# Performance work log

Hardware: AMD Instinct MI355X
Metric: run time of the kernel (lower is better)

Reference implementation:

```python
import math
import jax, jax.numpy as jnp
from jax import lax
import numpy as np

D_MODEL = 1024
BATCH = 4
SEQ = 8192
DEPTH = 2

GRID_W = 64
CTX_LEN = 256
HEAD_DIM = 64
N_HEADS = D_MODEL // HEAD_DIM
HEADS_A = N_HEADS // 2
HEADS_B = N_HEADS - HEADS_A
GQA_GROUP = 4
KV_A = HEADS_A // GQA_GROUP
KV_B = HEADS_B // GQA_GROUP
WINDOW = 128
Q_BLOCK = 128
HEADS_C = D_MODEL // (2 * HEAD_DIM)
FFN_HIDDEN = ((8 * D_MODEL // 3 + 255) // 256) * 256
ROPE_THETA = 10000.0
EPS = 1e-6
NEG_INF = -1e30
N_EVEN = (DEPTH + 1) // 2
N_ODD = DEPTH // 2
EVEN_IN = (HEADS_A + 2 * KV_A + HEADS_B + 2 * KV_B) * HEAD_DIM
EVEN_OUT = (HEADS_A + HEADS_B) * HEAD_DIM
ODD_IN = 3 * 2 * HEADS_C * HEAD_DIM
ODD_OUT = HEADS_C * 2 * HEAD_DIM


def _rms(x, w):
    xf = x.astype(jnp.float32)
    y = xf * lax.rsqrt(jnp.mean(xf * xf, axis=-1, keepdims=True) + EPS)
    return (y * w.astype(jnp.float32)).astype(x.dtype)


def _axial_tables(rows):
    row = jnp.repeat(jnp.arange(rows, dtype=jnp.float32), GRID_W)
    col = jnp.tile(jnp.arange(GRID_W, dtype=jnp.float32), rows)
    n_freq = HEAD_DIM // 4
    inv = ROPE_THETA ** (-jnp.arange(n_freq, dtype=jnp.float32) / n_freq)
    ang = jnp.concatenate([row[:, None] * inv, col[:, None] * inv], axis=-1)
    return jnp.cos(ang), jnp.sin(ang)


def _rope(x, cos, sin):
    n = x.shape[1]
    bshape = (1, n) + (1,) * (x.ndim - 3) + (HEAD_DIM // 2,)
    c = cos.reshape(bshape).astype(x.dtype)
    s = sin.reshape(bshape).astype(x.dtype)
    xp = x.reshape(*x.shape[:-1], HEAD_DIM // 2, 2)
    x0, x1 = xp[..., 0], xp[..., 1]
    return jnp.stack([x0 * c - x1 * s, x0 * s + x1 * c], axis=-1).reshape(x.shape)


def _softmax(s, sink):
    if sink is None:
        return jax.nn.softmax(s, axis=-1)
    m = jnp.maximum(jnp.max(s, axis=-1, keepdims=True), sink)
    p = jnp.exp(s - m)
    return p / (jnp.sum(p, axis=-1, keepdims=True) + jnp.exp(sink - m))


def _to_blocks(q):
    b, n = q.shape[:2]
    return jnp.moveaxis(q.reshape(b, n // Q_BLOCK, Q_BLOCK, *q.shape[2:]), 1, 0)


def _from_blocks(o):
    o = jnp.moveaxis(o, 0, 1)
    return o.reshape(o.shape[0], o.shape[1] * o.shape[2], -1)


def _window_attend(q, k_lat, v_lat, k_ctx, v_ctx, sink):
    n = q.shape[1]
    n_ctx = k_ctx.shape[1]
    span = Q_BLOCK + 2 * WINDOW
    pad = ((0, 0), (WINDOW, WINDOW), (0, 0), (0, 0))
    k_pad = jnp.pad(k_lat, pad)
    v_pad = jnp.pad(v_lat, pad)
    scale = HEAD_DIM ** -0.5
    sink_b = sink.astype(jnp.float32)[None, :, :, None, None]

    def one_block(args):
        qb, i = args
        start = i * Q_BLOCK
        kw = lax.dynamic_slice_in_dim(k_pad, start, span, axis=1)
        vw = lax.dynamic_slice_in_dim(v_pad, start, span, axis=1)
        qpos = start + jnp.arange(Q_BLOCK)
        kpos = start - WINDOW + jnp.arange(span)
        ok = (jnp.abs(qpos[:, None] - kpos[None, :]) <= WINDOW) & (kpos[None, :] >= 0) & (kpos[None, :] < n)
        s_c = jnp.einsum('bqhgd,bkhd->bhgqk', qb, k_ctx).astype(jnp.float32) * scale
        s_w = jnp.einsum('bqhgd,bkhd->bhgqk', qb, kw).astype(jnp.float32) * scale
        s_w = jnp.where(ok, s_w, NEG_INF)
        p = _softmax(jnp.concatenate([s_c, s_w], axis=-1), sink_b).astype(v_lat.dtype)
        return (jnp.einsum('bhgqk,bkhd->bqhgd', p[..., :n_ctx], v_ctx)
                + jnp.einsum('bhgqk,bkhd->bqhgd', p[..., n_ctx:], vw))

    out = lax.map(one_block, (_to_blocks(q), jnp.arange(n // Q_BLOCK)))
    return _from_blocks(out)


def _dense_attend(q, k, v, sink):
    scale = HEAD_DIM ** -0.5
    sink_b = None if sink is None else sink.astype(jnp.float32)[None, :, :, None, None]

    def one_block(qb):
        s = jnp.einsum('bqhgd,bkhd->bhgqk', qb, k).astype(jnp.float32) * scale
        p = _softmax(s, sink_b).astype(v.dtype)
        return jnp.einsum('bhgqk,bkhd->bqhgd', p, v)

    return _from_blocks(lax.map(one_block, _to_blocks(q)))


def _diff_attend(q, k, v, lam):
    scale = HEAD_DIM ** -0.5

    def one_block(qb):
        s = jnp.einsum('bqhad,bkhad->bhaqk', qb, k).astype(jnp.float32) * scale
        p = jax.nn.softmax(s, axis=-1)
        a = (p[:, :, 0] - lam * p[:, :, 1]).astype(v.dtype)
        return jnp.einsum('bhqk,bkhe->bqhe', a, v)

    out = lax.map(one_block, _to_blocks(q))
    out = jnp.moveaxis(out, 0, 1)
    return out.reshape(out.shape[0], out.shape[1] * out.shape[2], *out.shape[3:])


def _even_mixer(hx, hc, w_in, w_out, qn_a, kn_a, qn_b, kn_b, sink_a, cos, sin, with_ctx):
    d = HEAD_DIM
    cuts = [int(v) for v in np.cumsum([HEADS_A * d, KV_A * d, KV_A * d, HEADS_B * d, KV_B * d])]

    def heads(p, use_rope):
        b, n = p.shape[:2]
        qa, ka, va, qb, kb, vb = jnp.split(p, cuts, axis=-1)
        qa = _rms(qa.reshape(b, n, HEADS_A, d), qn_a)
        ka = _rms(ka.reshape(b, n, KV_A, d), kn_a)
        qb = _rms(qb.reshape(b, n, HEADS_B, d), qn_b)
        kb = _rms(kb.reshape(b, n, KV_B, d), kn_b)
        if use_rope:
            qa, ka, qb, kb = _rope(qa, cos, sin), _rope(ka, cos, sin), _rope(qb, cos, sin), _rope(kb, cos, sin)
        return (qa.reshape(b, n, KV_A, GQA_GROUP, d), ka, va.reshape(b, n, KV_A, d),
                qb.reshape(b, n, KV_B, GQA_GROUP, d), kb, vb.reshape(b, n, KV_B, d))

    qa_x, ka_x, va_x, qb_x, kb_x, vb_x = heads(hx @ w_in, True)
    qa_c, ka_c, va_c, qb_c, kb_c, vb_c = heads(hc @ w_in, False)
    sink = sink_a.reshape(KV_A, GQA_GROUP)
    oa_x = _window_attend(qa_x, ka_x, va_x, ka_c, va_c, sink)
    ob_x = _dense_attend(qb_x, jnp.concatenate([kb_c, kb_x], axis=1),
                         jnp.concatenate([vb_c, vb_x], axis=1), None)
    out_x = jnp.concatenate([oa_x, ob_x], axis=-1) @ w_out
    out_c = None
    if with_ctx:
        oa_c = _dense_attend(qa_c, ka_c, va_c, sink)
        ob_c = _dense_attend(qb_c, kb_c, vb_c, None)
        out_c = jnp.concatenate([oa_c, ob_c], axis=-1) @ w_out
    return out_x, out_c


def _odd_mixer(hx, hc, w_in, w_out, qn, kn, lq1, lk1, lq2, lk2, subln_w, lam_init, cos, sin, with_ctx):
    d = HEAD_DIM
    qs = 2 * HEADS_C * d

    def heads(p, use_rope):
        b, n = p.shape[:2]
        q, k, v = jnp.split(p, [qs, 2 * qs], axis=-1)
        q = _rms(q.reshape(b, n, HEADS_C, 2, d), qn)
        k = _rms(k.reshape(b, n, HEADS_C, 2, d), kn)
        if use_rope:
            q, k = _rope(q, cos, sin), _rope(k, cos, sin)
        return q, k, v.reshape(b, n, HEADS_C, 2 * d)

    q_x, k_x, v_x = heads(hx @ w_in, True)
    q_c, k_c, v_c = heads(hc @ w_in, False)
    f32 = jnp.float32
    lam = (jnp.exp(jnp.sum(lq1.astype(f32) * lk1.astype(f32)))
           - jnp.exp(jnp.sum(lq2.astype(f32) * lk2.astype(f32))) + lam_init)

    def finish(o):
        o = _rms(o, subln_w) * (1.0 - lam_init)
        return o.reshape(o.shape[0], o.shape[1], -1) @ w_out

    o_x = _diff_attend(q_x, jnp.concatenate([k_c, k_x], axis=1), jnp.concatenate([v_c, v_x], axis=1), lam)
    out_x = finish(o_x)
    out_c = None
    if with_ctx:
        out_c = finish(_diff_attend(q_c, k_c, v_c, lam))
    return out_x, out_c


def _swiglu(h, w_in, w_out):
    gate, up = jnp.split(h @ w_in, 2, axis=-1)
    return (jax.nn.silu(gate) * up) @ w_out


def setup_inputs(seed: int = 0) -> dict:
    key = jax.random.key(seed)
    ks = jax.random.split(key, 26)
    f32 = jnp.float32

    def nrm(k, shape, s):
        return jax.random.normal(k, shape, f32) * s

    def gain(k, shape):
        return 1.0 + 0.02 * jax.random.normal(k, shape, f32)

    D, F, d = D_MODEL, FFN_HIDDEN, HEAD_DIM
    return {
        "x": nrm(ks[0], (BATCH, SEQ, D), 1.0),
        "c": nrm(ks[1], (BATCH, D), 1.0),
        "ctx": nrm(ks[2], (BATCH, CTX_LEN, D), 1.0),
        "c_ctx": nrm(ks[3], (D,), 1.0),
        "mod_w": nrm(ks[4], (DEPTH, D, 6 * D), 0.5 * D ** -0.5),
        "mod_b": nrm(ks[5], (DEPTH, 6 * D), 0.02),
        "norm_mix_w": gain(ks[6], (DEPTH, D)),
        "norm_ffn_w": gain(ks[7], (DEPTH, D)),
        "ev_w_in": nrm(ks[8], (N_EVEN, D, EVEN_IN), D ** -0.5),
        "ev_w_out": nrm(ks[9], (N_EVEN, EVEN_OUT, D), EVEN_OUT ** -0.5),
        "ev_qn_a": gain(ks[10], (N_EVEN, d)),
        "ev_kn_a": gain(ks[11], (N_EVEN, d)),
        "ev_qn_b": gain(ks[12], (N_EVEN, d)),
        "ev_kn_b": gain(ks[13], (N_EVEN, d)),
        "ev_sink_a": nrm(ks[14], (N_EVEN, HEADS_A), 0.5),
        "od_w_in": nrm(ks[15], (N_ODD, D, ODD_IN), D ** -0.5),
        "od_w_out": nrm(ks[16], (N_ODD, ODD_OUT, D), ODD_OUT ** -0.5),
        "od_qn": gain(ks[17], (N_ODD, d)),
        "od_kn": gain(ks[18], (N_ODD, d)),
        "od_lq1": nrm(ks[19], (N_ODD, d), 0.1),
        "od_lk1": nrm(ks[20], (N_ODD, d), 0.1),
        "od_lq2": nrm(ks[21], (N_ODD, d), 0.1),
        "od_lk2": nrm(ks[22], (N_ODD, d), 0.1),
        "od_subln": gain(ks[23], (N_ODD, 2 * d)),
        "ffn_w_in": nrm(ks[24], (DEPTH, D, 2 * F), D ** -0.5),
        "ffn_w_out": nrm(ks[25], (DEPTH, F, D), F ** -0.5),
    }


def reference(x, c, ctx, c_ctx, mod_w, mod_b, norm_mix_w, norm_ffn_w,
              ev_w_in, ev_w_out, ev_qn_a, ev_kn_a, ev_qn_b, ev_kn_b, ev_sink_a,
              od_w_in, od_w_out, od_qn, od_kn, od_lq1, od_lk1, od_lq2, od_lk2, od_subln,
              ffn_w_in, ffn_w_out):
    n_lat = x.shape[1]
    ROWS = n_lat // GRID_W
    cos, sin = _axial_tables(ROWS)
    s_c = jax.nn.silu(c)
    s_cc = jax.nn.silu(c_ctx)[None, :]
    for l in range(DEPTH):
        last = l == DEPTH - 1
        i = l // 2
        mx = (s_c @ mod_w[l] + mod_b[l])[:, None, :]
        mc = (s_cc @ mod_w[l] + mod_b[l])[:, None, :]
        shx1, scx1, gx1, shx2, scx2, gx2 = jnp.split(mx, 6, axis=-1)
        shc1, scc1, gc1, shc2, scc2, gc2 = jnp.split(mc, 6, axis=-1)
        hx = _rms(x, norm_mix_w[l]) * (1.0 + scx1) + shx1
        hc = _rms(ctx, norm_mix_w[l]) * (1.0 + scc1) + shc1
        if l % 2 == 0:
            ax, ac = _even_mixer(hx, hc, ev_w_in[i], ev_w_out[i], ev_qn_a[i], ev_kn_a[i],
                                 ev_qn_b[i], ev_kn_b[i], ev_sink_a[i], cos, sin, not last)
        else:
            lam_init = 0.8 - 0.6 * math.exp(-0.3 * l)
            ax, ac = _odd_mixer(hx, hc, od_w_in[i], od_w_out[i], od_qn[i], od_kn[i],
                                od_lq1[i], od_lk1[i], od_lq2[i], od_lk2[i], od_subln[i],
                                lam_init, cos, sin, not last)
        x = x + gx1 * ax
        x = x + gx2 * _swiglu(_rms(x, norm_ffn_w[l]) * (1.0 + scx2) + shx2, ffn_w_in[l], ffn_w_out[l])
        if not last:
            ctx = ctx + gc1 * ac
            ctx = ctx + gc2 * _swiglu(_rms(ctx, norm_ffn_w[l]) * (1.0 + scc2) + shc2, ffn_w_in[l], ffn_w_out[l])
    return x
```

## Files before the change

kernel.hip:

```cpp
#include <hip/hip_runtime.h>
#include <hip/hip_cooperative_groups.h>
#include <cstdio>
#include <cstdint>
namespace pg8 {
#define PG8_LAS __attribute__((address_space(3)))
typedef unsigned short bf16_t;
typedef short bf16x8 __attribute__((ext_vector_type(8)));
typedef float f32x4 __attribute__((ext_vector_type(4)));
typedef unsigned u32x4 __attribute__((ext_vector_type(4)));
constexpr int BM = 256, BK = 64, HALF = 128, HTB = HALF * BK * 2  , STAGE_BYTES = 8 * HTB, NXCD = 8, WGM = 8;

__host__ __device__ __forceinline__ int lds_byte(int r, int c) { const int st = (r >> 4) * 2 + (c >> 5), rr = r & 15, cc = c & 31, ob = rr * 64 + cc * 2; return st * 1024 + (ob ^ (((ob >> 9) & 1) << 5)); }
__host__ __device__ __forceinline__ void stage_rc(int b, int& R, int& C) { const int st = b / 1024, sb = b % 1024, swz = sb ^ (((sb >> 9) & 1) << 5); R = (st >> 1) * 16 + swz / 64; C = (st & 1) * 32 + (swz % 64) / 2; }
__host__ __device__ __forceinline__ int perm32(int rho) { const int n = rho >> 4, i = rho & 15; return 8 * (i >> 2) + 4 * n + (i & 3); }

struct Unit { int pm, pn; };
struct Gemm { const bf16_t* A; const bf16_t* Bt; int M, N, K; };

struct StaticOrder {
    int nM, nN, nwg, G, c;
    __host__ __device__ void init(int M, int N, int G_, int c_) { nM = M / BM; nN = N / BM; nwg = nM * nN; G = G_; c = c_; }
    __host__ __device__ bool next(int i, Unit& u) const {
        const long L = (long)i * G + c; if (L >= nwg) return false;
        int wgid = (int)L; { const int q = nwg / NXCD, r = nwg % NXCD, xcd = wgid % NXCD, off = wgid / NXCD; wgid = (xcd < r ? xcd * (q + 1) : r * (q + 1) + (xcd - r) * q) + off; }
        const int nig = WGM * nN, gid = wgid / nig, fm = gid * WGM, gsz = (nM - fm) < WGM ? (nM - fm) : WGM;
        u.pm = fm + ((wgid % nig) % gsz); u.pn = (wgid % nig) / gsz; return true;
    }
    __device__ __forceinline__ void a_ready(const Unit&) const {}
    __device__ __forceinline__ void done(const Unit&) const {}
};

__device__ __forceinline__ unsigned cvt_pk_bf16(float lo, float hi) { unsigned r; asm volatile("v_cvt_pk_bf16_f32 %0, %1, %2" : "=v"(r) : "v"(lo), "v"(hi)); return r; }
typedef float f32x2 __attribute__((ext_vector_type(2)));
constexpr int ROWS_PER_BATCH = 8448, TILES_PER_BATCH = 33;
struct EpiQKV {
    static constexpr bool PERM = true, AFTER_DRAIN = false;
    bf16_t* O; int ldc; int layer; const float* nq_a; const float* nk_a; const float* nq_b; const float* nk_b; const float* COS; const float* SIN; float qscale;
    __device__ __forceinline__ void operator()(const f32x4 (&acc)[2][2][4][2], const Unit& u, int wr, int wc, int fr, int fq) const {
        const int hd = u.pn * 4 + wc;
        const float* w = nullptr; bool isq = false;
        if (layer == 0) { if (hd < 8) { w = nq_a; isq = true; } else if (hd < 10) w = nk_a; else if (hd < 12) w = nullptr; else if (hd < 20) { w = nq_b; isq = true; } else if (hd < 22) w = nk_b; }
        else { if (hd < 16) { w = nq_a; isq = true; } else if (hd < 32) w = nk_a; }
        const int tt = u.pm % TILES_PER_BATCH; const bool rope = (w != nullptr) && (tt != 0);
        const float sc = isq ? qscale : 1.f;
        f32x4 wv[2][2];
#pragma unroll
        for (int bj = 0; bj < 2; ++bj)
#pragma unroll
            for (int n = 0; n < 2; ++n) wv[bj][n] = w ? *(const f32x4*)(w + 32 * bj + 8 * fq + 4 * n) : (f32x4){1.f, 1.f, 1.f, 1.f};
#pragma unroll
        for (int ai = 0; ai < 2; ++ai)
#pragma unroll
            for (int m = 0; m < 4; ++m) {
                const int rt = ai * HALF + wr * 64 + m * 16 + fr;
                f32x4 v[2][2];
#pragma unroll
                for (int bj = 0; bj < 2; ++bj)
#pragma unroll
                    for (int n = 0; n < 2; ++n) v[bj][n] = acc[ai][bj][m][n];
                if (w) {
                    float ss = 0.f;
#pragma unroll
                    for (int bj = 0; bj < 2; ++bj)
#pragma unroll
                        for (int n = 0; n < 2; ++n) { const f32x4 x = v[bj][n]; ss += (x[0] * x[0] + x[1] * x[1]) + (x[2] * x[2] + x[3] * x[3]); }
                    ss += __shfl_xor(ss, 16); ss += __shfl_xor(ss, 32);
                    const float rinv = 1.0f / sqrtf(ss * (1.0f / 64.0f) + 1e-6f);
#pragma unroll
                    for (int bj = 0; bj < 2; ++bj)
#pragma unroll
                        for (int n = 0; n < 2; ++n) v[bj][n] = (v[bj][n] * rinv) * wv[bj][n];
                }
                if (rope) {
                    const int tl = (tt - 1) * 256 + rt; const int pr = tl >> 6, pc = tl & 63;
#pragma unroll
                    for (int bj = 0; bj < 2; ++bj) {
                        const int p = bj ? pc : pr;
                        const f32x4 c4 = *(const f32x4*)(COS + p * 16 + 4 * fq), s4 = *(const f32x4*)(SIN + p * 16 + 4 * fq);
#pragma unroll
                        for (int n = 0; n < 2; ++n) {
                            const f32x4 x = v[bj][n]; f32x4 y;
                            y[0] = x[0] * c4[2 * n] - x[1] * s4[2 * n];         y[1] = x[0] * s4[2 * n] + x[1] * c4[2 * n];
                            y[2] = x[2] * c4[2 * n + 1] - x[3] * s4[2 * n + 1]; y[3] = x[2] * s4[2 * n + 1] + x[3] * c4[2 * n + 1];
                            v[bj][n] = y;
                        }
                    }
                }
                bf16_t* rowp = O + (size_t)(u.pm * BM + rt) * ldc + 64 * hd + 8 * fq;
#pragma unroll
                for (int bj = 0; bj < 2; ++bj) {
                    const f32x4 v0 = v[bj][0] * sc, v1 = v[bj][1] * sc;
                    u32x4 o; o.x = cvt_pk_bf16(v0[0], v0[1]); o.y = cvt_pk_bf16(v0[2], v0[3]); o.z = cvt_pk_bf16(v1[0], v1[1]); o.w = cvt_pk_bf16(v1[2], v1[3]);
                    *(u32x4*)(rowp + 32 * bj) = o;
                }
            }
    }
};
struct EpiRes {
    static constexpr bool PERM = true, AFTER_DRAIN = false;
    const float* src_x; const float* src_c; float* dst_x; float* dst_c; const float* gate;
    __device__ __forceinline__ void operator()(const f32x4 (&acc)[2][2][4][2], const Unit& u, int wr, int wc, int fr, int fq) const {
        const int b = u.pm / TILES_PER_BATCH, tt = u.pm % TILES_PER_BATCH;
        const float* s; float* d; const float* g;
        if (tt == 0) { s = src_c + (size_t)b * 256 * 1024; d = dst_c + (size_t)b * 256 * 1024; g = gate + 4 * 6144; }
        else { const size_t o = ((size_t)b * 8192 + (size_t)(tt - 1) * 256) * 1024; s = src_x + o; d = dst_x + o; g = gate + b * 6144; }
        const int col0 = u.pn * BM + wc * 32 + 8 * fq;
        f32x4 gv[2][2];
#pragma unroll
        for (int bj = 0; bj < 2; ++bj)
#pragma unroll
            for (int n = 0; n < 2; ++n) gv[bj][n] = *(const f32x4*)(g + col0 + bj * HALF + 4 * n);
#pragma unroll
        for (int ai = 0; ai < 2; ++ai)
#pragma unroll
            for (int m = 0; m < 4; ++m) {
                const size_t off = (size_t)(ai * HALF + wr * 64 + m * 16 + fr) * 1024 + col0;
#pragma unroll
                for (int bj = 0; bj < 2; ++bj)
#pragma unroll
                    for (int n = 0; n < 2; ++n) { const f32x4 x = *(const f32x4*)(s + off + bj * HALF + 4 * n); *(f32x4*)(d + off + bj * HALF + 4 * n) = x + gv[bj][n] * acc[ai][bj][m][n]; }
            }
    }
};
struct EpiSwiglu {
    static constexpr bool PERM = true, AFTER_DRAIN = false;
    bf16_t* H; int ldh;
    __device__ __forceinline__ void operator()(const f32x4 (&acc)[2][2][4][2], const Unit& u, int wr, int wc, int fr, int fq) const {
        const int col0 = u.pn * HALF + wc * 32 + 8 * fq;
#pragma unroll
        for (int ai = 0; ai < 2; ++ai)
#pragma unroll
            for (int m = 0; m < 4; ++m) {
                bf16_t* rowp = H + (size_t)(u.pm * BM + ai * HALF + wr * 64 + m * 16 + fr) * ldh + col0;
                f32x4 h[2];
#pragma unroll
                for (int n = 0; n < 2; ++n) {
                    const f32x4 g = acc[ai][0][m][n], up = acc[ai][1][m][n];
#pragma unroll
                    for (int j = 0; j < 4; ++j) h[n][j] = g[j] * __builtin_amdgcn_rcpf(1.0f + __builtin_amdgcn_exp2f(-1.4426950408889634f * g[j])) * up[j];
                }
                u32x4 o; o.x = cvt_pk_bf16(h[0][0], h[0][1]); o.y = cvt_pk_bf16(h[0][2], h[0][3]); o.z = cvt_pk_bf16(h[1][0], h[1][1]); o.w = cvt_pk_bf16(h[1][2], h[1][3]);
                *(u32x4*)rowp = o;
            }
    }
};
template <class Epi, class Sched, bool ALIGN_EPI = false, bool SP2 = false>
__device__ __forceinline__ void gemm_phase(PG8_LAS unsigned char* lds, const Gemm g, const Sched& S, const Epi& E) {
    int tid_l = threadIdx.x; asm volatile("" : "+v"(tid_l));
    const int tid = tid_l, wid = __builtin_amdgcn_readfirstlane(tid >> 6), lane = tid & 63, wr = wid >> 2, wc = wid & 3, fr = lane & 15, fq = lane >> 4;
// ... 437 lines not shown
    GAPB2(o[2]=__builtin_amdgcn_mfma_f32_32x32x16_bf16(PAF(3),VFR(3),o[2],0,0,0), C1,12); \
    GAPB2(o[3]=__builtin_amdgcn_mfma_f32_32x32x16_bf16(PAF(3),VFR(7),o[3],0,0,0), C1,14); \
    }while(0)
  int t=1;
  for(;t+5<NT;t+=2){
    STEP(pB0,pB1,pA0,pA1,t,true,true,true);     WAIT_BAR(3); RESC(); ROT();
    STEP(pA0,pA1,pB0,pB1,t+1,true,true,true);   WAIT_BAR(3); RESC(); ROT();
  }
  #define ENDW(tt) do{ if((tt)+3<NT){WAIT_BAR(3);} else if((tt)+2<NT){WAIT_BAR(2);} else {WAIT_BAR(0);} }while(0)
  for(;t+1<NT;t+=2){
    STEP(pB0,pB1,pA0,pA1,t,(t+3<NT),(t+1<NT),(t+1<NT));       ENDW(t);   RESC(); ROT();
    STEP(pA0,pA1,pB0,pB1,t+1,(t+4<NT),(t+2<NT),(t+2<NT));     ENDW(t+1); RESC(); ROT();
  }
  STEP(pB0,pB1,pA0,pA1,NT-1,false,false,false); RESC();
  { float sacc=pB0[0]+pB0[1]; _Pragma("unroll") for(int r=2;r<16;++r)sacc+=pB0[r]; _Pragma("unroll") for(int r=0;r<16;++r)sacc+=pB1[r]; l_reg+=sacc;
    pw0=(u32x4){PKW(pB0,0),PKW(pB0,2),PKW(pB0,4),PKW(pB0,6)};pw1=(u32x4){PKW(pB0,8),PKW(pB0,10),PKW(pB0,12),PKW(pB0,14)};pw2=(u32x4){PKW(pB1,0),PKW(pB1,2),PKW(pB1,4),PKW(pB1,6)};pw3=(u32x4){PKW(pB1,8),PKW(pB1,10),PKW(pB1,12),PKW(pB1,14)};
    SBAR(); pvw(o,vb0+2*sl_cur,PAF(0),PAF(1),PAF(2),PAF(3)); }
  #undef PKW
  #undef PAF
  #undef VFR
  #undef PIN
  #undef MX3
  #undef GAPA
  #undef GAPB
  #undef EX
  #undef VRD
  #undef VRD2
  #undef GAPB2
  #undef KRD
  #undef STEP
  #undef ENDW
  {auto rr=__builtin_amdgcn_permlane32_swap(__float_as_uint(l_reg),__float_as_uint(l_reg),false,false);l_reg=__uint_as_float(rr[0])+__uint_as_float(rr[1]);}
  l_reg+=__builtin_amdgcn_exp2f(sinkl2-mhat);
  if(hi==0)wsf[32+r32]=l_reg;asm volatile("s_waitcnt lgkmcnt(0)":::"memory");
  float rli[16];
  #pragma unroll
  for(int r=0;r<16;++r)rli[r]=__builtin_amdgcn_rcpf(wsf[32+crow(r,hi)]);
  bf16*Ow=Ou+(long)(wid*QBLK)*PO;
  { bf16*stg=(bf16*)(shm+OST_)+wid*2048;
    #pragma unroll
    for(int p=0;p<2;++p){
      #pragma unroll
      for(int r=0;r<16;++r){const int orow=crow(r,hi);
        #pragma unroll
        for(int d0=0;d0<2;++d0)stg[orow*64+d0*32+r32]=__float2bfloat16(o[2*p+d0][r]*rli[r]);}
      asm volatile("s_waitcnt lgkmcnt(0)":::"memory");
      #pragma unroll
      for(int i=0;i<4;++i){const int row=i*8+(lane>>3),ch=lane&7; const u32x4 v=*(const u32x4*)(stg+row*64+ch*8); ATTN_STORE16(Ow+(long)row*PO+p*64+ch*8,v);}
      asm volatile("s_waitcnt lgkmcnt(0)":::"memory"); } }
  asm volatile("s_waitcnt lgkmcnt(0)\n\ts_barrier":::"memory");
  #undef DMA_K
  #undef TROW
  #undef DMA_V
  #undef CMASK
  #undef START
  #undef RESC
  #undef ROT
}
#undef SBAR
#undef WAIT_BAR
}
namespace cg = cooperative_groups;
constexpr int NWAVES = 8;
constexpr int DM = 1024, NB = 4, NSEQ = 8192, NCTX = 256, RPB = 8448, MROWS = NB * RPB  , FFH = 2816;
constexpr int QKVP = 3072;
constexpr size_t MiB = 1u << 20;
constexpr size_t WS_MOD = 1 * MiB;
constexpr size_t WS_ROPE = 1 * MiB + 512 * 1024;
constexpr size_t WS_WIN0 = 2 * MiB, WS_WOUT0 = 5 * MiB, WS_WIN1 = 7 * MiB, WS_WOUT1 = 13 * MiB, WS_WF1 = 15 * MiB, WS_WF2 = 37 * MiB;
constexpr size_t WS_CTXS = 48 * MiB;
constexpr size_t WS_HN = 52 * MiB;
constexpr size_t WS_QKV = 118 * MiB;
constexpr size_t WS_O1 = 318 * MiB, WS_O2 = 384 * MiB;
constexpr size_t WS_END = 450 * MiB;
constexpr int LDS_BYTES = 147456;

#define LAS __attribute__((address_space(3)))
typedef unsigned short bf16;
typedef unsigned v4u __attribute__((ext_vector_type(4)));
typedef float f32x4 __attribute__((ext_vector_type(4)));
__device__ __forceinline__ unsigned f2bf(float f) { unsigned u = __builtin_bit_cast(unsigned, f); return (u + 0x7fffu + ((u >> 16) & 1u)) >> 16; }
__device__ __forceinline__ unsigned pk2(float lo, float hi) { return f2bf(lo) | (f2bf(hi) << 16); }
__device__ __forceinline__ float bf2f(unsigned short h) { return __builtin_bit_cast(float, (unsigned)h << 16); }
__device__ __forceinline__ float wave_sum(float v) {
#pragma unroll
    for (int o = 1; o < 64; o <<= 1) v += __shfl_xor(v, o);
    return v;
}
__device__ __forceinline__ float silu_f(float v) { return v / (1.0f + expf(-v)); }

struct Args { const float* in[26]; float* out; unsigned char* ws; };

__device__ __forceinline__ void transpose_item(const float* W, int K, int N, bf16* WT, int k0, int n0, int pr0, LAS float* scr, int lane) {
#pragma unroll 8
    for (int i = 0; i < 32; ++i) { const int kk = 2 * i + (lane >> 5); scr[kk * 33 + (lane & 31)] = W[(size_t)(k0 + kk) * N + n0 + (lane & 31)]; }
    asm volatile("s_waitcnt lgkmcnt(0)" ::: "memory");
    const int c = lane & 7;
#pragma unroll
    for (int j = 0; j < 4; ++j) { const int n = (lane >> 3) + 8 * j; const LAS float* s = scr + (8 * c) * 33 + n;
        v4u o; o.x = pk2(s[0 * 33], s[1 * 33]); o.y = pk2(s[2 * 33], s[3 * 33]); o.z = pk2(s[4 * 33], s[5 * 33]); o.w = pk2(s[6 * 33], s[7 * 33]);
        *(v4u*)(WT + (size_t)(pr0 + n) * K + k0 + 8 * c) = o; }
    asm volatile("s_waitcnt lgkmcnt(0)" ::: "memory");
}
template <int PMODE> __device__ __forceinline__ void transpose_matrix_item(const float* W, int K, int N, bf16* WT, int item, LAS float* scr, int lane) {
    const int nblk = N / 32, kb = item / nblk, nb = item % nblk, k0 = 64 * kb, n0 = 32 * nb;
    int pr0 = n0;
    if (PMODE == 1) { const int pn = n0 >> 8, r = n0 & 255, wc = r >> 6, bj = (r >> 5) & 1; pr0 = pn * 256 + bj * 128 + wc * 32; }
    if (PMODE == 2) { const int half = N / 2, bj = n0 >= half ? 1 : 0, c = n0 - bj * half, pn = c >> 7, q = c & 127; pr0 = pn * 256 + bj * 128 + q; }
    transpose_item(W, K, N, WT, k0, n0, pr0, scr, lane);
}

typedef const __attribute__((address_space(4))) Args* KP;
__device__ __forceinline__ KP kargs() { KP p = (KP)__builtin_amdgcn_kernarg_segment_ptr(); asm volatile("" : "+s"(p)); return p; }
#define PH_PTRS \
    KP ka = kargs(); unsigned char* ws = ka->ws; (void)ws; \
    int bx = blockIdx.x; asm volatile("" : "+s"(bx)); const int G = gridDim.x; const int vcu = (G % 8 == 0) ? (bx % 8) * (G / 8) + bx / 8 : bx; const int gw = vcu * NWAVES + wave, NGW = G * NWAVES; (void)gw; (void)NGW; \
    float* MOD = (float*)(ws + WS_MOD); float* COS = (float*)(ws + WS_ROPE); float* SIN = COS + 128 * 16; (void)MOD; (void)COS; (void)SIN; \
    bf16* WIN0 = (bf16*)(ws + WS_WIN0); bf16* WOUT0 = (bf16*)(ws + WS_WOUT0); bf16* WIN1 = (bf16*)(ws + WS_WIN1); bf16* WOUT1 = (bf16*)(ws + WS_WOUT1); (void)WIN0; (void)WOUT0; (void)WIN1; (void)WOUT1; \
    bf16* WF1 = (bf16*)(ws + WS_WF1); bf16* WF2 = (bf16*)(ws + WS_WF2); (void)WF1; (void)WF2; \
    float* CTXS = (float*)(ws + WS_CTXS); bf16* HN = (bf16*)(ws + WS_HN); bf16* QKV = (bf16*)(ws + WS_QKV); bf16* HF = (bf16*)(ws + WS_QKV); (void)CTXS; (void)HN; (void)QKV; (void)HF; \
    bf16* O1 = (bf16*)(ws + WS_O1); bf16* O2 = (bf16*)(ws + WS_O2); (void)O1; (void)O2; \
    const float* x_in = ka->in[0]; const float* ctx_in = ka->in[2]; float* out = ka->out; (void)x_in; (void)ctx_in; (void)out; \
    const float* modl = MOD + (size_t)layer * 5 * 6144; (void)modl;

__global__ void __launch_bounds__(NWAVES * 64, 2) fwd_mega(Args args) {
    extern __shared__ __attribute__((aligned(16))) unsigned char lds[];
    cg::grid_group grid = cg::this_grid();
    LAS unsigned char* ldsl = (LAS unsigned char*)lds;
    const int wave = __builtin_amdgcn_readfirstlane(threadIdx.x >> 6);

    {
        const int tid = threadIdx.x, lane = tid & 63; const int layer = 0; PH_PTRS
        LAS float* sS = (LAS float*)ldsl;
        LAS float* red = (LAS float*)(ldsl + 32768);
        for (int i = tid; i < 5 * 1024; i += NWAVES * 64) { const int r = i >> 10, k = i & 1023; const float v = r < 4 ? ka->in[1][r * 1024 + k] : ka->in[3][k]; sS[i] = silu_f(v); }
        __syncthreads();
        for (int task = bx; task < 192; task += G) {
            const int l = task / 96, n0 = (task % 96) * 64;
            const float* W = ka->in[4] + (size_t)l * 1024 * 6144 + n0 + lane;
            float a0 = 0.f, a1 = 0.f, a2 = 0.f, a3 = 0.f, a4 = 0.f;
            const int kb = wave * 128;
#pragma unroll 8
            for (int k = 0; k < 128; ++k) { const float wv = W[(size_t)(kb + k) * 6144];
                a0 += sS[kb + k] * wv; a1 += sS[1024 + kb + k] * wv; a2 += sS[2048 + kb + k] * wv; a3 += sS[3072 + kb + k] * wv; a4 += sS[4096 + kb + k] * wv; }
            red[(wave * 5 + 0) * 64 + lane] = a0; red[(wave * 5 + 1) * 64 + lane] = a1; red[(wave * 5 + 2) * 64 + lane] = a2; red[(wave * 5 + 3) * 64 + lane] = a3; red[(wave * 5 + 4) * 64 + lane] = a4;
            __syncthreads();
            if (tid < 320) { const int r = tid >> 6; float s = ka->in[5][l * 6144 + n0 + lane];
#pragma unroll
                for (int w8 = 0; w8 < 8; ++w8) s += red[(w8 * 5 + r) * 64 + lane];
                MOD[(size_t)(l * 5 + r) * 6144 + n0 + lane] = s; }
            __syncthreads();
        }
        { const int gt = bx * (NWAVES * 64) + tid;
          if (gt < 2048) { const int p = gt >> 4, f = gt & 15;
            const float inv = exp2f(-(float)f * (13.287712379549449f / 16.0f)); const float ang = (float)p * inv;
            const double xa = (double)ang; const double kq = rint(xa * 0.15915494309189535); const double r = xa - kq * 6.283185307179586476925;
            const double r2 = r * r; double sn = 0.0, cs = 0.0, ts = r, tc = 1.0;
            for (int i = 0; i < 16; ++i) { cs += tc; sn += ts; tc = -tc * r2 / (double)((2 * i + 1) * (2 * i + 2)); ts = -ts * r2 / (double)((2 * i + 2) * (2 * i + 3)); }
            COS[gt] = (float)cs; SIN[gt] = (float)sn; } }
        { v4u* pad = (v4u*)(QKV + (size_t)MROWS * QKVP); const int n16 = 128 * QKVP * 2 / 16;
          for (int i = bx * (NWAVES * 64) + tid; i < n16; i += G * NWAVES * 64) pad[i] = (v4u){0u, 0u, 0u, 0u}; }
        LAS float* scr = (LAS float*)(ldsl + wave * 16384);
        constexpr int I_IN0 = 16 * (1536 / 32), I_SQ = 16 * 32, I_IN1 = 16 * (3072 / 32), I_F1 = 16 * (2 * FFH / 32), I_F2 = (FFH / 64) * 32;
        constexpr int NITEMS = I_IN0 + I_SQ + I_IN1 + I_SQ + 2 * I_F1 + 2 * I_F2;
        for (int it = gw; it < NITEMS; it += NGW) {
            int r = it;
            if (r < I_IN0) { transpose_matrix_item<1>(ka->in[8], DM, 1536, WIN0, r, scr, lane); continue; } r -= I_IN0;
            if (r < I_SQ) { transpose_matrix_item<0>(ka->in[9], DM, DM, WOUT0, r, scr, lane); continue; } r -= I_SQ;
            if (r < I_IN1) { transpose_matrix_item<1>(ka->in[15], DM, 3072, WIN1, r, scr, lane); continue; } r -= I_IN1;
            if (r < I_SQ) { transpose_matrix_item<0>(ka->in[16], DM, DM, WOUT1, r, scr, lane); continue; } r -= I_SQ;
            if (r < 2 * I_F1) { const int l = r / I_F1; transpose_matrix_item<2>(ka->in[24] + (size_t)l * DM * 2 * FFH, DM, 2 * FFH, WF1 + (size_t)l * 2 * FFH * DM, r % I_F1, scr, lane); continue; } r -= 2 * I_F1;
            { const int l = r / I_F2; transpose_matrix_item<0>(ka->in[25] + (size_t)l * FFH * DM, FFH, DM, WF2 + (size_t)l * DM * FFH, r % I_F2, scr, lane); }
        }
    }
    grid.sync();

#pragma unroll 1
    for (int layer = 0; layer < 2; ++layer) {
#pragma unroll 1
        for (int which = 0; which < 2; ++which) {
            if (which == 1) {
            }
            {
                int lane = threadIdx.x; asm volatile("" : "+v"(lane)); lane &= 63;
                PH_PTRS
                const float* nw = (which ? ka->in[7] : ka->in[6]) + layer * 1024;
                const bool first = (layer == 0 && which == 0);
                for (int R = gw; R < MROWS; R += NGW) {
                    const int b = R / RPB, t = R % RPB;
                    const float* src; const float* mv;
                    if (t < NCTX) { if (layer == 1 && which == 1) continue; src = (first ? ctx_in : CTXS) + ((size_t)b * NCTX + t) * DM; mv = modl + 4 * 6144; }
                    else { src = (first ? x_in : out) + ((size_t)b * NSEQ + (t - NCTX)) * DM; mv = modl + b * 6144; }
                    const float* shp = mv + (which ? 3 : 0) * DM; const float* scp = mv + (which ? 4 : 1) * DM;
                    f32x4 v[4]; float ss = 0.f;
#pragma unroll
                    for (int j = 0; j < 4; ++j) { v[j] = *(const f32x4*)(src + 4 * lane + 256 * j); ss += (v[j][0] * v[j][0] + v[j][1] * v[j][1]) + (v[j][2] * v[j][2] + v[j][3] * v[j][3]); }
                    const float rinv = 1.0f / sqrtf(wave_sum(ss) * (1.0f / 1024.0f) + 1e-6f);
                    unsigned long long* o8 = (unsigned long long*)(HN + (size_t)R * DM) + lane;
#pragma unroll
                    for (int j = 0; j < 4; ++j) { const f32x4 w4 = *(const f32x4*)(nw + 4 * lane + 256 * j), sh = *(const f32x4*)(shp + 4 * lane + 256 * j), sc = *(const f32x4*)(scp + 4 * lane + 256 * j);
                        const f32x4 y = (v[j] * rinv) * w4 * (sc + 1.0f) + sh;
                        o8[64 * j] = (unsigned long long)pk2(y[0], y[1]) | ((unsigned long long)pk2(y[2], y[3]) << 32); }
                }
            }
            grid.sync();
            if (which == 0) {
                {
                    PH_PTRS
                    const int NW_ = layer == 0 ? 1536 : 3072;
                    pg8::Gemm g{HN, layer == 0 ? WIN0 : WIN1, MROWS, NW_, DM}; pg8::StaticOrder S; S.init(MROWS, NW_, G, bx);
                    pg8::EpiQKV E{QKV, QKVP, layer, layer == 0 ? ka->in[10] : ka->in[17], layer == 0 ? ka->in[11] : ka->in[18], ka->in[12], ka->in[13], COS, SIN, attn_body::C2};
                    pg8::gemm_phase<pg8::EpiQKV, pg8::StaticOrder, true, true>(ldsl, g, S, E);
                }
                grid.sync();
                {
                    PH_PTRS
                    typedef attn_body::bf16 abf; const abf* Qb = (const abf*)QKV; const float* sink = ka->in[14];
                    const int NU = layer == 0 ? (1024 + 1024 + 64) : 2048;
                    for (int U = vcu; U < NU; U += G) {
                        const abf *q, *k, *vv; abf* o; int NT = 132, q0 = 0, mode = 0; float sk = -INFINITY;
                        if (layer == 0) {
                            if (U < 2048) { const int isA = U >> 10, i = (U >> 8) & 3, v = U & 255, xcd = v >> 5, j = v & 31, uu = j * 4 + i, gq = uu >> 5, qb = uu & 31, b = xcd >> 1, kvh = xcd & 1, head = kvh * 4 + gq;
                                const size_t qrow = (size_t)b * RPB + NCTX + (size_t)qb * 256, krow = (size_t)b * RPB;
                                if (!isA) { q = Qb + qrow * QKVP + 768 + head * 64; k = Qb + krow * QKVP + 1280 + kvh * 64; vv = Qb + krow * QKVP + 1408 + kvh * 64; o = (abf*)O1 + qrow * DM + 512 + head * 64; }
                                else { q = Qb + qrow * QKVP + head * 64; k = Qb + krow * QKVP + 512 + kvh * 64; vv = Qb + krow * QKVP + 640 + kvh * 64; o = (abf*)O1 + qrow * DM + head * 64; NT = 12; q0 = qb * 256; mode = 1; sk = sink[head] * 1.4426950408889634f; }
                            } else { const int c = U - 2048, b = c >> 4, hh = c & 15; const size_t krow = (size_t)b * RPB; NT = 4;
                                if (hh < 8) { q = Qb + krow * QKVP + hh * 64; k = Qb + krow * QKVP + 512 + (hh >> 2) * 64; vv = Qb + krow * QKVP + 640 + (hh >> 2) * 64; o = (abf*)O1 + krow * DM + hh * 64; sk = sink[hh] * 1.4426950408889634f; }
                                else { const int hb = hh - 8; q = Qb + krow * QKVP + 768 + hb * 64; k = Qb + krow * QKVP + 1280 + (hb >> 2) * 64; vv = Qb + krow * QKVP + 1408 + (hb >> 2) * 64; o = (abf*)O1 + krow * DM + 512 + hb * 64; } }
                        } else {
                            const int i = U >> 8, v = U & 255, xcd = v >> 5, j = v & 31, combo = xcd * 4 + (i >> 1), b = combo >> 3, h = combo & 7, uu = (i & 1) * 32 + j, a = uu >> 5, qb = uu & 31;
                            const size_t qrow = (size_t)b * RPB + NCTX + (size_t)qb * 256, krow = (size_t)b * RPB;
                            q = Qb + qrow * QKVP + (h * 2 + a) * 64; k = Qb + krow * QKVP + 1024 + (h * 2 + a) * 64; vv = Qb + krow * QKVP + 2048 + h * 128; o = (abf*)(a ? O2 : O1) + qrow * DM + h * 128; mode = 2;
                        }
                        sk = __builtin_bit_cast(float, __builtin_amdgcn_readfirstlane(__builtin_bit_cast(int, sk)));
                        if (mode == 2) attn_body::attn_unit_w<8, QKVP, QKVP, QKVP, DM>(q, k, vv, o, NT, (char*)lds);
                        else if (mode == 1) attn_body::attn_unit<1, 8, QKVP, QKVP, QKVP, DM>(q, k, vv, o, NT, q0, sk, (char*)lds);
                        else attn_body::attn_unit<0, 8, QKVP, QKVP, QKVP, DM>(q, k, vv, o, NT, q0, sk, (char*)lds);
                    }
                }
                grid.sync();
                bool ain_hn = false;
                if (layer == 1) {
                    int lane = threadIdx.x; asm volatile("" : "+v"(lane)); lane &= 63;
                    PH_PTRS
                    const float lam_init = 0.8f - 0.6f * 0.7408182206817179f;
                    float d1 = ka->in[19][lane] * ka->in[20][lane], d2 = ka->in[21][lane] * ka->in[22][lane];
                    d1 = wave_sum(d1); d2 = wave_sum(d2);
                    const float lam = expf(d1) - expf(d2) + lam_init;
                    const float* sw = ka->in[23] + (lane & 7) * 16;
                    f32x4 swv[4];
#pragma unroll
                    for (int j = 0; j < 4; ++j) swv[j] = *(const f32x4*)(sw + 4 * j) * (1.0f - lam_init);
                    for (int R = gw; R < MROWS; R += NGW) {
                        if (R % RPB < NCTX) continue;
                        const v4u* p1 = (const v4u*)(O1 + (size_t)R * DM + lane * 16); const v4u* p2 = (const v4u*)(O2 + (size_t)R * DM + lane * 16);
                        v4u a[2] = {p1[0], p1[1]}, c[2] = {p2[0], p2[1]};
                        float o[16]; float ss = 0.f;
#pragma unroll
                        for (int q = 0; q < 2; ++q)
#pragma unroll
                            for (int e = 0; e < 4; ++e) { const unsigned ua = a[q][e], uc = c[q][e];
                                const float lo = __builtin_bit_cast(float, ua << 16) - lam * __builtin_bit_cast(float, uc << 16), hi = __builtin_bit_cast(float, ua & 0xffff0000u) - lam * __builtin_bit_cast(float, uc & 0xffff0000u);
                                o[q * 8 + e * 2] = lo; o[q * 8 + e * 2 + 1] = hi; ss += lo * lo + hi * hi; }
                        ss += __shfl_xor(ss, 1); ss += __shfl_xor(ss, 2); ss += __shfl_xor(ss, 4);
                        const float rinv = 1.0f / sqrtf(ss * (1.0f / 128.0f) + 1e-6f);
                        v4u w[2];
#pragma unroll
                        for (int q = 0; q < 2; ++q)
#pragma unroll
                            for (int e = 0; e < 4; ++e) { const int i0 = q * 8 + e * 2; w[q][e] = pk2(o[i0] * rinv * swv[i0 >> 2][i0 & 3], o[i0 + 1] * rinv * swv[(i0 + 1) >> 2][(i0 + 1) & 3]); }
                        v4u* dst = (v4u*)(HN + (size_t)R * DM + lane * 16); dst[0] = w[0]; dst[1] = w[1];
                    }
                    grid.sync();
                    ain_hn = true;
                }
                {
                    PH_PTRS
                    pg8::Gemm g{ain_hn ? HN : O1, layer == 0 ? WOUT0 : WOUT1, MROWS, DM, DM}; pg8::StaticOrder S; S.init(MROWS, DM, G, bx);
                    pg8::EpiRes E{layer == 0 ? x_in : out, layer == 0 ? ctx_in : CTXS, out, CTXS, modl + 2 * DM};
                    pg8::gemm_phase<pg8::EpiRes, pg8::StaticOrder, true, true>(ldsl, g, S, E);
                }
                grid.sync();
            } else {
                {
                    PH_PTRS
                    pg8::Gemm g{HN, WF1 + (size_t)layer * 2 * FFH * DM, MROWS, 2 * FFH, DM}; pg8::StaticOrder S; S.init(MROWS, 2 * FFH, G, bx);
                    pg8::EpiSwiglu E{HF, FFH};
                    pg8::gemm_phase<pg8::EpiSwiglu, pg8::StaticOrder, true, true>(ldsl, g, S, E);
                }
                grid.sync();
                {
                    PH_PTRS
                    pg8::Gemm g{HF, WF2 + (size_t)layer * DM * FFH, MROWS, DM, FFH}; pg8::StaticOrder S; S.init(MROWS, DM, G, bx);
                    pg8::EpiRes E{out, CTXS, out, CTXS, modl + 5 * DM};
                    pg8::gemm_phase<pg8::EpiRes, pg8::StaticOrder, true, true>(ldsl, g, S, E);
                }
                if (layer == 0) grid.sync();
            }
        }
    }
}

extern "C" void kernel_launch(void* const* d_in, const int* in_sizes, int n_in, void* d_out, int out_size, void* d_ws, size_t ws_size, hipStream_t stream) {
    static int grid = 0;
    if (grid == 0) {
        if (n_in != 26 || ws_size < WS_END) { fprintf(stderr, "kernel_launch: unexpected n_in %d / ws %zu\n", n_in, ws_size); grid = -1; return; }
        int dev = 0, cus = 0, per_cu = 0;
        hipGetDevice(&dev); hipDeviceGetAttribute(&cus, hipDeviceAttributeMultiprocessorCount, dev);
        hipFuncSetAttribute((const void*)fwd_mega, hipFuncAttributeMaxDynamicSharedMemorySize, LDS_BYTES);
        hipOccupancyMaxActiveBlocksPerMultiprocessor(&per_cu, (const void*)fwd_mega, NWAVES * 64, LDS_BYTES);
        if (per_cu < 1) { fprintf(stderr, "kernel_launch: occupancy query says %d blocks/CU\n", per_cu); per_cu = 1; }
        (void)hipGetLastError();
        grid = cus * 1;
    }
    if (grid < 0) return;
    Args a{};
    for (int i = 0; i < 26; ++i) a.in[i] = (const float*)d_in[i];
    a.out = (float*)d_out; a.ws = (unsigned char*)d_ws;
    void* kargs[] = {&a};
    hipError_t e = hipLaunchCooperativeKernel((const void*)fwd_mega, dim3(grid), dim3(NWAVES * 64), kargs, LDS_BYTES, stream);
    if (e != hipSuccess) fprintf(stderr, "cooperative launch failed: %s (grid %d)\n", hipGetErrorString(e), grid);
}
```

Baseline: 4.942 ms.

## Skip context row tiles in last layer, batch row norms, use DPP reductions

In the last layer the output-projection and FFN GEMMs now walk only the latent row tiles through a SkipOrder that steps over each batch's context tile, because context outputs are unused there. Wave reductions switch from shfl_xor to DPP and permlane-swap instructions. The RMSNorm/adaLN and differential-attention sub-norm row loops now handle four rows per wave to increase memory-level parallelism. Compile-time PROBE_LOOP repeat hooks are added for per-phase timing; they are off by default.

After: 4.795 ms. 1.03x faster.

```diff
diff --git a/kernel.hip b/kernel.hip
--- a/kernel.hip
+++ b/kernel.hip
@@ -2,6 +2,11 @@
 #include <hip/hip_cooperative_groups.h>
 #include <cstdio>
 #include <cstdint>
+template <int CTRL> __device__ __forceinline__ float dppf(float v) { return __builtin_bit_cast(float, __builtin_amdgcn_update_dpp(0, __builtin_bit_cast(int, v), CTRL, 0xf, 0xf, true)); }
+__device__ __forceinline__ float xsum16(float v) { float a = v, b = v; asm volatile("s_nop 1\n\tv_permlane16_swap_b32 %0, %1" : "+v"(a), "+v"(b)); return a + b; }
+__device__ __forceinline__ float xsum32(float v) { float a = v, b = v; asm volatile("s_nop 1\n\tv_permlane32_swap_b32 %0, %1" : "+v"(a), "+v"(b)); return a + b; }
+__device__ __forceinline__ float xsum8(float v) { v += dppf<0xB1>(v); v += dppf<0x4E>(v); v += dppf<0x141>(v); return v; }
+__device__ __forceinline__ float xsum64(float v) { v = xsum8(v); v += dppf<0x140>(v); v = xsum16(v); return xsum32(v); }
 namespace pg8 {
 #define PG8_LAS __attribute__((address_space(3)))
 typedef unsigned short bf16_t;
@@ -64,7 +69,7 @@
                     for (int bj = 0; bj < 2; ++bj)
 #pragma unroll
                         for (int n = 0; n < 2; ++n) { const f32x4 x = v[bj][n]; ss += (x[0] * x[0] + x[1] * x[1]) + (x[2] * x[2] + x[3] * x[3]); }
-                    ss += __shfl_xor(ss, 16); ss += __shfl_xor(ss, 32);
+                    ss = xsum32(xsum16(ss));
                     const float rinv = 1.0f / sqrtf(ss * (1.0f / 64.0f) + 1e-6f);
 #pragma unroll
                     for (int bj = 0; bj < 2; ++bj)
@@ -668,11 +673,7 @@
 __device__ __forceinline__ unsigned f2bf(float f) { unsigned u = __builtin_bit_cast(unsigned, f); return (u + 0x7fffu + ((u >> 16) & 1u)) >> 16; }
 __device__ __forceinline__ unsigned pk2(float lo, float hi) { return f2bf(lo) | (f2bf(hi) << 16); }
 __device__ __forceinline__ float bf2f(unsigned short h) { return __builtin_bit_cast(float, (unsigned)h << 16); }
-__device__ __forceinline__ float wave_sum(float v) {
-#pragma unroll
-    for (int o = 1; o < 64; o <<= 1) v += __shfl_xor(v, o);
-    return v;
-}
+__device__ __forceinline__ float wave_sum(float v) { return xsum64(v); }
 __device__ __forceinline__ float silu_f(float v) { return v / (1.0f + expf(-v)); }
 
 struct Args { const float* in[26]; float* out; unsigned char* ws; };
@@ -696,6 +697,17 @@
     transpose_item(W, K, N, WT, k0, n0, pr0, scr, lane);
 }
 
+#ifndef PROBE_REP
+#define PROBE_REP 0
+#endif
+#define PROBE_LOOP(cond) _Pragma("unroll 1") for (int rep_ = 0; rep_ < ((cond) ? 2 : 1); ++rep_)
+struct SkipOrder {
+    pg8::StaticOrder S; bool skip;
+    __device__ void init(int N, bool skip_, int G, int c) { skip = skip_; S.init(skip_ ? NB * NSEQ : MROWS, N, G, c); }
+    __device__ __forceinline__ bool next(int i, pg8::Unit& u) const { const bool ok = S.next(i, u); if (skip) u.pm += (u.pm >> 5) + 1; return ok; }
+    __device__ __forceinline__ void a_ready(const pg8::Unit&) const {}
+    __device__ __forceinline__ void done(const pg8::Unit&) const {}
+};
 typedef const __attribute__((address_space(4))) Args* KP;
 __device__ __forceinline__ KP kargs() { KP p = (KP)__builtin_amdgcn_kernarg_segment_ptr(); asm volatile("" : "+s"(p)); return p; }
 #define PH_PTRS \
@@ -715,6 +727,7 @@
     LAS unsigned char* ldsl = (LAS unsigned char*)lds;
     const int wave = __builtin_amdgcn_readfirstlane(threadIdx.x >> 6);
 
+    PROBE_LOOP(PROBE_REP == 1)
     {
         const int tid = threadIdx.x, lane = tid & 63; const int layer = 0; PH_PTRS
         LAS float* sS = (LAS float*)ldsl;
@@ -767,30 +780,39 @@
         for (int which = 0; which < 2; ++which) {
             if (which == 1) {
             }
+            PROBE_LOOP(PROBE_REP == 2)
             {
                 int lane = threadIdx.x; asm volatile("" : "+v"(lane)); lane &= 63;
                 PH_PTRS
                 const float* nw = (which ? ka->in[7] : ka->in[6]) + layer * 1024;
                 const bool first = (layer == 0 && which == 0);
-                for (int R = gw; R < MROWS; R += NGW) {
+                for (int R = gw * 4; R < MROWS; R += NGW * 4) {
                     const int b = R / RPB, t = R % RPB;
                     const float* src; const float* mv;
                     if (t < NCTX) { if (layer == 1 && which == 1) continue; src = (first ? ctx_in : CTXS) + ((size_t)b * NCTX + t) * DM; mv = modl + 4 * 6144; }
                     else { src = (first ? x_in : out) + ((size_t)b * NSEQ + (t - NCTX)) * DM; mv = modl + b * 6144; }
                     const float* shp = mv + (which ? 3 : 0) * DM; const float* scp = mv + (which ? 4 : 1) * DM;
-                    f32x4 v[4]; float ss = 0.f;
-#pragma unroll
-                    for (int j = 0; j < 4; ++j) { v[j] = *(const f32x4*)(src + 4 * lane + 256 * j); ss += (v[j][0] * v[j][0] + v[j][1] * v[j][1]) + (v[j][2] * v[j][2] + v[j][3] * v[j][3]); }
-                    const float rinv = 1.0f / sqrtf(wave_sum(ss) * (1.0f / 1024.0f) + 1e-6f);
-                    unsigned long long* o8 = (unsigned long long*)(HN + (size_t)R * DM) + lane;
+                    f32x4 v[4][4]; float ss[4];
+#pragma unroll
+                    for (int i = 0; i < 4; ++i)
+#pragma unroll
+                        for (int j = 0; j < 4; ++j) v[i][j] = *(const f32x4*)(src + (size_t)i * DM + 4 * lane + 256 * j);
+#pragma unroll
+                    for (int i = 0; i < 4; ++i) { float s = 0.f;
+#pragma unroll
+                        for (int j = 0; j < 4; ++j) s += (v[i][j][0] * v[i][j][0] + v[i][j][1] * v[i][j][1]) + (v[i][j][2] * v[i][j][2] + v[i][j][3] * v[i][j][3]);
+                        ss[i] = 1.0f / sqrtf(wave_sum(s) * (1.0f / 1024.0f) + 1e-6f); }
 #pragma unroll
                     for (int j = 0; j < 4; ++j) { const f32x4 w4 = *(const f32x4*)(nw + 4 * lane + 256 * j), sh = *(const f32x4*)(shp + 4 * lane + 256 * j), sc = *(const f32x4*)(scp + 4 * lane + 256 * j);
-                        const f32x4 y = (v[j] * rinv) * w4 * (sc + 1.0f) + sh;
-                        o8[64 * j] = (unsigned long long)pk2(y[0], y[1]) | ((unsigned long long)pk2(y[2], y[3]) << 32); }
+                        const f32x4 ws4 = w4 * (sc + 1.0f);
+#pragma unroll
+                        for (int i = 0; i < 4; ++i) { const f32x4 y = (v[i][j] * ss[i]) * ws4 + sh;
+                            ((unsigned long long*)(HN + (size_t)(R + i) * DM))[lane + 64 * j] = (unsigned long long)pk2(y[0], y[1]) | ((unsigned long long)pk2(y[2], y[3]) << 32); } }
                 }
             }
             grid.sync();
             if (which == 0) {
+                PROBE_LOOP(PROBE_REP == 3)
                 {
                     PH_PTRS
                     const int NW_ = layer == 0 ? 1536 : 3072;
@@ -799,6 +821,7 @@
                     pg8::gemm_phase<pg8::EpiQKV, pg8::StaticOrder, true, true>(ldsl, g, S, E);
                 }
                 grid.sync();
+                PROBE_LOOP((PROBE_REP == 4 && layer == 0) || (PROBE_REP == 5 && layer == 1))
                 {
                     PH_PTRS
                     typedef attn_body::bf16 abf; const abf* Qb = (const abf*)QKV; const float* sink = ka->in[14];
@@ -837,49 +860,56 @@
                     f32x4 swv[4];
 #pragma unroll
                     for (int j = 0; j < 4; ++j) swv[j] = *(const f32x4*)(sw + 4 * j) * (1.0f - lam_init);
-                    for (int R = gw; R < MROWS; R += NGW) {
-                        if (R % RPB < NCTX) continue;
-                        const v4u* p1 = (const v4u*)(O1 + (size_t)R * DM + lane * 16); const v4u* p2 = (const v4u*)(O2 + (size_t)R * DM + lane * 16);
-                        v4u a[2] = {p1[0], p1[1]}, c[2] = {p2[0], p2[1]};
-                        float o[16]; float ss = 0.f;
-#pragma unroll
-                        for (int q = 0; q < 2; ++q)
-#pragma unroll
-                            for (int e = 0; e < 4; ++e) { const unsigned ua = a[q][e], uc = c[q][e];
-                                const float lo = __builtin_bit_cast(float, ua << 16) - lam * __builtin_bit_cast(float, uc << 16), hi = __builtin_bit_cast(float, ua & 0xffff0000u) - lam * __builtin_bit_cast(float, uc & 0xffff0000u);
-                                o[q * 8 + e * 2] = lo; o[q * 8 + e * 2 + 1] = hi; ss += lo * lo + hi * hi; }
-                        ss += __shfl_xor(ss, 1); ss += __shfl_xor(ss, 2); ss += __shfl_xor(ss, 4);
-                        const float rinv = 1.0f / sqrtf(ss * (1.0f / 128.0f) + 1e-6f);
-                        v4u w[2];
-#pragma unroll
-                        for (int q = 0; q < 2; ++q)
-#pragma unroll
-                            for (int e = 0; e < 4; ++e) { const int i0 = q * 8 + e * 2; w[q][e] = pk2(o[i0] * rinv * swv[i0 >> 2][i0 & 3], o[i0 + 1] * rinv * swv[(i0 + 1) >> 2][(i0 + 1) & 3]); }
-                        v4u* dst = (v4u*)(HN + (size_t)R * DM + lane * 16); dst[0] = w[0]; dst[1] = w[1];
+                    for (int R0 = gw * 4; R0 < MROWS; R0 += NGW * 4) {
+                        if (R0 % RPB < NCTX) continue;
+                        v4u a[4][2], c[4][2];
+#pragma unroll
+                        for (int i = 0; i < 4; ++i) { const v4u* p1 = (const v4u*)(O1 + (size_t)(R0 + i) * DM + lane * 16); const v4u* p2 = (const v4u*)(O2 + (size_t)(R0 + i) * DM + lane * 16);
+                            a[i][0] = p1[0]; a[i][1] = p1[1]; c[i][0] = p2[0]; c[i][1] = p2[1]; }
+#pragma unroll
+                        for (int i = 0; i < 4; ++i) {
+                            float o[16]; float ss = 0.f;
+#pragma unroll
+                            for (int q = 0; q < 2; ++q)
+#pragma unroll
+                                for (int e = 0; e < 4; ++e) { const unsigned ua = a[i][q][e], uc = c[i][q][e];
+                                    const float lo = __builtin_bit_cast(float, ua << 16) - lam * __builtin_bit_cast(float, uc << 16), hi = __builtin_bit_cast(float, ua & 0xffff0000u) - lam * __builtin_bit_cast(float, uc & 0xffff0000u);
+                                    o[q * 8 + e * 2] = lo; o[q * 8 + e * 2 + 1] = hi; ss += lo * lo + hi * hi; }
+                            ss = xsum8(ss);
+                            const float rinv = 1.0f / sqrtf(ss * (1.0f / 128.0f) + 1e-6f);
+                            v4u w[2];
+#pragma unroll
+                            for (int q = 0; q < 2; ++q)
+#pragma unroll
+                                for (int e = 0; e < 4; ++e) { const int i0 = q * 8 + e * 2; w[q][e] = pk2(o[i0] * rinv * swv[i0 >> 2][i0 & 3], o[i0 + 1] * rinv * swv[(i0 + 1) >> 2][(i0 + 1) & 3]); }
+                            v4u* dst = (v4u*)(HN + (size_t)(R0 + i) * DM + lane * 16); dst[0] = w[0]; dst[1] = w[1];
+                        }
                     }
                     grid.sync();
                     ain_hn = true;
                 }
+                PROBE_LOOP(PROBE_REP == 8 && layer == 0)
                 {
                     PH_PTRS
-                    pg8::Gemm g{ain_hn ? HN : O1, layer == 0 ? WOUT0 : WOUT1, MROWS, DM, DM}; pg8::StaticOrder S; S.init(MROWS, DM, G, bx);
+                    pg8::Gemm g{ain_hn ? HN : O1, layer == 0 ? WOUT0 : WOUT1, MROWS, DM, DM}; SkipOrder S; S.init(DM, layer == 1, G, bx);
                     pg8::EpiRes E{layer == 0 ? x_in : out, layer == 0 ? ctx_in : CTXS, out, CTXS, modl + 2 * DM};
-                    pg8::gemm_phase<pg8::EpiRes, pg8::StaticOrder, true, true>(ldsl, g, S, E);
+                    pg8::gemm_phase<pg8::EpiRes, SkipOrder, true, true>(ldsl, g, S, E);
                 }
                 grid.sync();
             } else {
+                PROBE_LOOP(PROBE_REP == 7)
                 {
                     PH_PTRS
-                    pg8::Gemm g{HN, WF1 + (size_t)layer * 2 * FFH * DM, MROWS, 2 * FFH, DM}; pg8::StaticOrder S; S.init(MROWS, 2 * FFH, G, bx);
+                    pg8::Gemm g{HN, WF1 + (size_t)layer * 2 * FFH * DM, MROWS, 2 * FFH, DM}; SkipOrder S; S.init(2 * FFH, layer == 1, G, bx);
                     pg8::EpiSwiglu E{HF, FFH};
-                    pg8::gemm_phase<pg8::EpiSwiglu, pg8::StaticOrder, true, true>(ldsl, g, S, E);
+                    pg8::gemm_phase<pg8::EpiSwiglu, SkipOrder, true, true>(ldsl, g, S, E);
                 }
                 grid.sync();
                 {
                     PH_PTRS
-                    pg8::Gemm g{HF, WF2 + (size_t)layer * DM * FFH, MROWS, DM, FFH}; pg8::StaticOrder S; S.init(MROWS, DM, G, bx);
+                    pg8::Gemm g{HF, WF2 + (size_t)layer * DM * FFH, MROWS, DM, FFH}; SkipOrder S; S.init(DM, layer == 1, G, bx);
                     pg8::EpiRes E{out, CTXS, out, CTXS, modl + 5 * DM};
-                    pg8::gemm_phase<pg8::EpiRes, pg8::StaticOrder, true, true>(ldsl, g, S, E);
+                    pg8::gemm_phase<pg8::EpiRes, SkipOrder, true, true>(ldsl, g, S, E);
                 }
                 if (layer == 0) grid.sync();
             }
```
